# Kernel tuning notes

Hardware: AMD Instinct MI355X
Metric: run time of the kernel (lower is better)

## Reference

```python
import math
import jax, jax.numpy as jnp
from jax import lax

D_MODEL = 1024
BATCH = 32
SEQ = 256
DEPTH = 4
DEC_BATCH = 4
DEC_SEQ = 1024

GRID_W = 64
MIX_W = 512
HG_HEADS = 4
HG_DK = 128
HG_DV = MIX_W // HG_HEADS
HG_CHUNK = 16
ML_HEADS = 4
ML_DK = 128
ML_DV = MIX_W // ML_HEADS
ML_CHUNK = 64
MB_HEADS = 8
MB_HEADDIM = MIX_W // MB_HEADS
MB_DINNER = MIX_W
MB_GROUPS = 2
MB_DSTATE = 64
MB_CONV = 3
MB_XBC = MB_DINNER + 2 * MB_GROUPS * MB_DSTATE
MB_CHUNK = 64
D_FF = 2816
N_BRANCH = 3
N_MOD = 9
ALPHA = (2 * DEPTH) ** 0.25
BETA = (8 * DEPTH) ** -0.25
LN_EPS = 1e-5
RMS_EPS = 1e-6
IN_SIZES = (HG_HEADS * HG_DK, HG_HEADS * HG_DV, HG_HEADS * HG_DV, 2 * HG_HEADS * HG_DK,
            ML_HEADS * ML_DK, ML_HEADS * ML_DK, ML_HEADS * ML_DV, ML_HEADS * ML_DV, 2 * ML_HEADS, 2 * ML_HEADS,
            MB_DINNER, MB_XBC, 2 * MB_HEADS, N_BRANCH * D_MODEL)
D_IN = sum(IN_SIZES)


def _split_points():
    pts, acc = [], 0
    for s in IN_SIZES[:-1]:
        acc += s
        pts.append(acc)
    return pts


def _causal(t):
    return jnp.tril(jnp.ones((t, t), dtype=bool))


def _layernorm(x, g, b):
    xf = x.astype(jnp.float32)
    mu = jnp.mean(xf, -1, keepdims=True)
    var = jnp.mean(jnp.square(xf - mu), -1, keepdims=True)
    return ((xf - mu) * lax.rsqrt(var + LN_EPS) * g + b).astype(x.dtype)


def _head_rms(x, g):
    xf = x.astype(jnp.float32)
    y = xf * lax.rsqrt(jnp.mean(xf * xf, -1, keepdims=True) + RMS_EPS)
    return y.reshape(x.shape[0], x.shape[1], -1) * g


def _modulate(x, shift, scale):
    return x * (1 + scale) + shift


def _swiglu(x, w_gu, w_down):
    a, b = jnp.split(jnp.einsum('bld,df->blf', x, w_gu), 2, axis=-1)
    return jnp.einsum('blf,fd->bld', jax.nn.silu(a) * b, w_down)


def _dwconv(x, w, b):
    out = lax.conv_general_dilated(x, w[:, None, :], window_strides=(1,), padding='SAME',
                                   dimension_numbers=('NWC', 'WIO', 'NWC'),
                                   feature_group_count=x.shape[-1])
    return out + b


def _state_scan(decay, contrib, s0):
    def step(s, dc):
        d, cn = dc
        return d * s + cn, s
    s_fin, s_in = lax.scan(step, s0, (jnp.moveaxis(decay, 1, 0), jnp.moveaxis(contrib, 1, 0)))
    return jnp.moveaxis(s_in, 0, 1), s_fin


def _bidir(scan_fn, args_f, args_b, state):
    y_f, s_f = scan_fn(*args_f, tuple(s[:, 0] for s in state))
    y_b, s_b = scan_fn(*(jnp.flip(a, 1) for a in args_b), tuple(s[:, 1] for s in state))
    return y_f + jnp.flip(y_b, 1), tuple(jnp.stack([a, b], axis=1) for a, b in zip(s_f, s_b))


def _hgrn2_scan(q, k, v, logf, state):
    (s0,) = state
    bsz, seq, h, dk = q.shape
    t = HG_CHUNK
    n = seq // t
    q, k, logf = [a.astype(jnp.float32).reshape(bsz, n, t, h, dk) for a in (q, k, logf)]
    v = v.astype(jnp.float32).reshape(bsz, n, t, h, HG_DV)
    b = jnp.cumsum(logf, axis=2)
    b_last = b[:, :, -1]
    e = b[:, :, :, None] - b[:, :, None, :]
    e = jnp.where(_causal(t)[:, :, None, None], e, -jnp.inf)
    att = jnp.einsum('bnthk,bnshk,bntshk->bntsh', q, k, jnp.exp(e))
    o = jnp.einsum('bntsh,bnshv->bnthv', att, v)
    contrib = jnp.einsum('bnshk,bnshv->bnhkv', k * jnp.exp(b_last[:, :, None] - b), v)
    s_in, s_fin = _state_scan(jnp.exp(b_last)[..., None], contrib, s0.astype(jnp.float32))
    o = o + jnp.einsum('bnthk,bnhkv->bnthv', q * jnp.exp(b), s_in)
    return o.reshape(bsz, seq, h, HG_DV), (s_fin,)


def _mlstm_scan(q, k, v, ig, logf, state):
    c0, n0, m0 = state
    bsz, seq, h, dk = q.shape
    t = ML_CHUNK
    n = seq // t
    q, k = [a.astype(jnp.float32).reshape(bsz, n, t, h, dk) for a in (q, k)]
    v = v.astype(jnp.float32).reshape(bsz, n, t, h, ML_DV)
    ig, logf = [a.astype(jnp.float32).reshape(bsz, n, t, h) for a in (ig, logf)]
    b = jnp.cumsum(logf, axis=2)
    b_last = b[:, :, -1]
    g = b_last[:, :, None] - b + ig
    g_max = jnp.max(g, axis=2)
    wg = jnp.exp(g - g_max[:, :, None])
    c_loc = jnp.einsum('bnsh,bnshk,bnshv->bnhkv', wg, k, v)
    n_loc = jnp.einsum('bnsh,bnshk->bnhk', wg, k)

    def step(carry, inp):
        cm, nm, mm = carry
        bl, gm, cl, nl = inp
        m_new = jnp.maximum(bl + mm, gm)
        a = jnp.exp(bl + mm - m_new)
        s = jnp.exp(gm - m_new)
        return (a[..., None, None] * cm + s[..., None, None] * cl, a[..., None] * nm + s[..., None] * nl, m_new), (cm, nm, mm)

    xs = tuple(jnp.moveaxis(a, 1, 0) for a in (b_last, g_max, c_loc, n_loc))
    init = (c0.astype(jnp.float32), n0.astype(jnp.float32), m0.astype(jnp.float32))
    (c_f, n_f, m_f), (c_in, n_in, m_in) = lax.scan(step, init, xs)
    c_in, n_in, m_in = [jnp.moveaxis(a, 0, 1) for a in (c_in, n_in, m_in)]
    bt = jnp.swapaxes(b, 2, 3)
    it = jnp.swapaxes(ig, 2, 3)
    dlog = jnp.where(_causal(t), bt[..., :, None] - bt[..., None, :] + it[..., None, :], -jnp.inf)
    m_inter = bt + m_in[..., None]
    m_t = jnp.maximum(m_inter, jnp.max(dlog, -1))
    s = jnp.exp(dlog - m_t[..., None]) * jnp.einsum('bnthk,bnshk->bnhts', q, k)
    w_inter = jnp.exp(m_inter - m_t)
    num = (jnp.einsum('bnhts,bnshv->bnthv', s, v)
           + jnp.swapaxes(w_inter, 2, 3)[..., None] * jnp.einsum('bnthk,bnhkv->bnthv', q, c_in))
    den = jnp.sum(s, -1) + w_inter * jnp.einsum('bnthk,bnhk->bnht', q, n_in)
    den = jnp.maximum(jnp.abs(den), jnp.exp(-m_t))
    hout = num / jnp.swapaxes(den, 2, 3)[..., None]
    return hout.reshape(bsz, seq, h, ML_DV), (c_f, n_f, m_f)


def _ssd_scan(x, dt, la, bm, cm, state):
    (h0,) = state
    bsz, seq, h, p = x.shape
    t = MB_CHUNK
    n = seq // t
    x = x.astype(jnp.float32).reshape(bsz, n, t, h, p)
    dt = dt.reshape(bsz, n, t, h)
    bm = bm.astype(jnp.float32).reshape(bsz, n, t, h, MB_DSTATE)
    cm = cm.astype(jnp.float32).reshape(bsz, n, t, h, MB_DSTATE)
    a = jnp.cumsum(la.reshape(bsz, n, t, h), axis=2)
    a_last = a[:, :, -1]
    at = jnp.swapaxes(a, 2, 3)
    seg = jnp.where(_causal(t), at[..., :, None] - at[..., None, :], -jnp.inf)
    xdt = x * dt[..., None]
    cb = jnp.einsum('bnthd,bnshd->bnhts', cm, bm)
    y = jnp.einsum('bnhts,bnshp->bnthp', jnp.exp(seg) * cb, xdt)
    contrib = jnp.einsum('bnshd,bnshp->bnhpd', bm * jnp.exp(a_last[:, :, None] - a)[..., None], xdt)
    h_in, h_fin = _state_scan(jnp.exp(a_last)[..., None, None], contrib, h0.astype(jnp.float32))
    y = y + jnp.einsum('bnthd,bnhpd->bnthp', cm * jnp.exp(a)[..., None], h_in)
    return y.reshape(bsz, seq, h, p), (h_fin,)


def _token_mixer(hin, p, states):
    bsz, seq = hin.shape[0], hin.shape[1]
    u = jnp.einsum('bld,de->ble', hin, p['w_in'])
    (hq, hi, hg, hf, mq, mk, mv, mo, mi, mf, mz, mxbc, mdt, bg) = jnp.split(u, _split_points(), axis=-1)
    hg_s, ml_c, ml_n, ml_m, mb_s = states

    lb = p['hg_lb']
    q = jax.nn.silu(hq).reshape(bsz, seq, HG_HEADS, HG_DK)
    iv = hi.reshape(bsz, seq, HG_HEADS, HG_DV)
    fpre = hf.astype(jnp.float32).reshape(bsz, seq, 2, HG_HEADS, HG_DK)
    logf = jnp.logaddexp(jnp.log(lb), jnp.log1p(-lb) + jax.nn.log_sigmoid(fpre))
    kk = (1.0 - lb) * jax.nn.sigmoid(-fpre)
    o_hg, hg_new = _bidir(_hgrn2_scan, (q, kk[:, :, 0], iv, logf[:, :, 0]),
                          (q, kk[:, :, 1], iv, logf[:, :, 1]), (hg_s,))
    y_hg = _head_rms(o_hg, p['hg_norm_g']) * jax.nn.silu(hg.astype(jnp.float32))

    qm = mq.reshape(bsz, seq, ML_HEADS, ML_DK)
    km = mk.reshape(bsz, seq, ML_HEADS, ML_DK) * (ML_DK ** -0.5)
    vm = mv.reshape(bsz, seq, ML_HEADS, ML_DV)
    gb = p['ml_gate_b']
    ig = mi.astype(jnp.float32).reshape(bsz, seq, 2, ML_HEADS) + gb[0]
    lf = jax.nn.log_sigmoid(mf.astype(jnp.float32).reshape(bsz, seq, 2, ML_HEADS) + gb[1])
    h_ml, ml_new = _bidir(_mlstm_scan, (qm, km, vm, ig[:, :, 0], lf[:, :, 0]),
                          (qm, km, vm, ig[:, :, 1], lf[:, :, 1]), (ml_c, ml_n, ml_m))
    y_ml = _head_rms(h_ml, p['ml_norm_g']) * jax.nn.sigmoid(mo.astype(jnp.float32))

    xbc = jax.nn.silu(_dwconv(mxbc, p['mb_conv_w'], p['mb_conv_b']))
    mx, mb_b, mb_c = jnp.split(xbc, [MB_DINNER, MB_DINNER + MB_GROUPS * MB_DSTATE], axis=-1)
    mx = mx.reshape(bsz, seq, MB_HEADS, MB_HEADDIM)
    rep = MB_HEADS // MB_GROUPS
    mb_b = jnp.repeat(mb_b.reshape(bsz, seq, MB_GROUPS, MB_DSTATE), rep, axis=2)
    mb_c = jnp.repeat(mb_c.reshape(bsz, seq, MB_GROUPS, MB_DSTATE), rep, axis=2)
    dt = jax.nn.softplus(mdt.astype(jnp.float32).reshape(bsz, seq, 2, MB_HEADS) + p['mb_dt_bias'])
    la = dt * -jnp.exp(p['mb_a_log'].astype(jnp.float32))
    y_mb, mb_new = _bidir(_ssd_scan, (mx, dt[:, :, 0], la[:, :, 0], mb_b, mb_c),
                          (mx, dt[:, :, 1], la[:, :, 1], mb_b, mb_c), (mb_s,))
    y_mb = y_mb + p['mb_d'][:, None] * mx
    y_mb = _head_rms((y_mb.reshape(bsz, seq, MB_DINNER) * jax.nn.silu(mz.astype(jnp.float32)))[:, :, None], p['mb_norm_g'])

    br = jnp.stack([y_hg, y_ml, y_mb], axis=2).astype(hin.dtype)
    proj = jnp.einsum('blcr,crd->blcd', br, p['w_branch'])
    gates = jax.nn.sigmoid(bg.reshape(bsz, seq, N_BRANCH, D_MODEL))
    y = jnp.einsum('blcd,de->ble', gates * proj, p['w_out'])
    return y, (hg_new[0], ml_new[0], ml_new[1], ml_new[2], mb_new[0])


def _layer(x, mod, p, states):
    sh1, sc1, g1, sh2, sc2, g2, sh3, sc3, g3 = jnp.split(mod, N_MOD, axis=-1)
    x = _layernorm(ALPHA * x + 0.5 * g1 * _swiglu(_modulate(x, sh1, sc1), p['ffn_w_gu'][0], p['ffn_w_down'][0]),
                   p['ln_g'][0], p['ln_b'][0])
    y, new_states = _token_mixer(_modulate(x, sh2, sc2), p, states)
    x = _layernorm(ALPHA * x + g2 * y, p['ln_g'][1], p['ln_b'][1])
    x = _layernorm(ALPHA * x + 0.5 * g3 * _swiglu(_modulate(x, sh3, sc3), p['ffn_w_gu'][1], p['ffn_w_down'][1]),
                   p['ln_g'][2], p['ln_b'][2])
# ... rest of the reference not shown
```

## Files before the change

kernel.hip:

```cpp
#include <hip/hip_runtime.h>
#include <hip/hip_cooperative_groups.h>
#include <cstdio>
namespace cg = cooperative_groups;

typedef __attribute__((ext_vector_type(8))) short bf16x8;
typedef __attribute__((ext_vector_type(4))) float f32x4;
typedef unsigned short u16;

constexpr int D = 1024, TCTX = 8192, TT = 12288, DFF = 2816, DIN = 8992, DINP = 9216;
constexpr int HQ = 0, HI = 512, HGO = 1024, HF = 1536, MQ = 2560, MK = 3072, MV = 3584, MO = 4096, MI = 4608, MF = 4616,
              MZ = 4624, MXBC = 5136, MDT = 5904, BG = 5920;
constexpr float ALPHA = 1.681792830507429f;
constexpr int NTHR = 512, NW = 8;
constexpr int LDS_BYTES = 163840;

constexpr size_t OFF_CTR = 0;
constexpr size_t OFF_BAR = 256;
constexpr size_t OFF_LNCNT = 16384;
constexpr size_t CTL_BYTES = 32768;
constexpr size_t OFF_XBUF = CTL_BYTES;
constexpr size_t OFF_WGU = OFF_XBUF + (size_t)TT * 4 * 8;
constexpr size_t OFF_WDN = OFF_WGU + (size_t)2 * 5632 * 1024 * 2;
constexpr size_t OFF_WIN = OFF_WDN + (size_t)2 * 1024 * 2816 * 2;
constexpr size_t OFF_WBR = OFF_WIN + (size_t)DINP * 1024 * 2;
// ... 645 lines not shown
    EpiResidLn E{(u16*)(p.ws + OFF_X), p.out, (u16*)(p.ws + OFF_XM), MOD + (size_t)l * 5 * 9216, goff, gs,
                 p.in[11] + (size_t)(l * 3 + lni) * D, p.in[12] + (size_t)(l * 3 + lni) * D, MOD + (size_t)ml * 5 * 9216, shoff, final_ ? 0 : 1,
                 (unsigned long long*)(p.ws + OFF_XBUF), (unsigned*)(p.ws + OFF_LNCNT), 32u * (unsigned)(l * 3 + lni + 1)};
    pg8::gemm_phase((LAS unsigned char*)smem, g, S, E);
    convert_on_idle(p, l, lni == 0 ? 0 : (lni == 1 ? 2 : 3), smem);
}
__device__ __forceinline__ void phase_inproj(const Params& p, int l, unsigned char* smem) {
    pg8::Gemm g{(const u16*)(p.ws + OFF_XM), (const u16*)(p.ws + OFF_WIN + (size_t)(l & 1) * WSET), 1024};
    pg8::Sched S; S.init(48, 36, (int)gridDim.x, fresh_bid(), 0);
    EpiU E{(u16*)(p.ws + OFF_U), (const float*)(p.ws + OFF_LBS) + l * 1024};
    pg8::gemm_phase((LAS unsigned char*)smem, g, S, E);
}
__device__ __forceinline__ void phase_branch(const Params& p, int l, unsigned char* smem) {
    pg8::Gemm g{(const u16*)(p.ws + OFF_Y), (const u16*)(p.ws + OFF_WBR + (size_t)(l & 1) * WSET), 512};
    pg8::Sched S; S.init(48, 4, (int)gridDim.x, fresh_bid(), 1);
    EpiBranch E{(const u16*)(p.ws + OFF_U), (u16*)(p.ws + OFF_Z), (u16*)(p.ws + OFF_G)};
    pg8::gemm_phase((LAS unsigned char*)smem, g, S, E);
    convert_on_idle(p, l, 1, smem);
}

__device__ __forceinline__ float conv_xbc(const u16* U, int t0, int L, int pos, int c, float w0, float w1, float w2, float bias) {
    const u16* base = U + (size_t)t0 * DINP + MXBC + c;
    float m1 = bf2f(base[(size_t)pos * DINP]);
    float m0 = pos > 0 ? bf2f(base[(size_t)(pos - 1) * DINP]) : 0.f;
    float m2 = pos + 1 < L ? bf2f(base[(size_t)(pos + 1) * DINP]) : 0.f;
    return silu(w0 * m0 + w1 * m1 + w2 * m2 + bias);
}

#define WL128(j, v, coff) { const int ch_ = tid + (j) * 256, i_ = ch_ >> 4, cc_ = ch_ & 15; const int pos_ = dir ? (L - 1 - (cbase + i_)) : (cbase + i_); \
    v = *(const uint4*)(U + (size_t)(t0 + pos_) * DINP + (coff) + cc_ * 8); }
#define WS128(j, v, dst) { const int ch_ = tid + (j) * 256, i_ = ch_ >> 4, cc_ = ch_ & 15; *(uint4*)((dst) + i_ * 136 + cc_ * 8) = v; }
#define WL64(j, v, coff) { const int ch_ = tid + (j) * 256, i_ = ch_ >> 3, cc_ = ch_ & 7; const int pos_ = dir ? (L - 1 - (cbase + i_)) : (cbase + i_); \
    v = *(const uint4*)(U + (size_t)(t0 + pos_) * DINP + (coff) + cc_ * 8); }
#define WL64G(j, v, base, stride, coff) { const int ch_ = tid + (j) * 256, i_ = ch_ >> 3, cc_ = ch_ & 7; const int pos_ = dir ? (L - 1 - (cbase + i_)) : (cbase + i_); \
    v = *(const uint4*)((base) + (size_t)(t0 + pos_) * (stride) + (coff) + cc_ * 8); }
#define WS64(j, v, dst) { const int ch_ = tid + (j) * 256, i_ = ch_ >> 3, cc_ = ch_ & 7; *(uint4*)((dst) + i_ * 136 + cc_ * 8) = v; }
#define WST64(j, v) { const int ch_ = tid + (j) * 256, i_ = ch_ >> 3, cc_ = ch_ & 7; _Pragma("unroll") for (int e_ = 0; e_ < 8; ++e_) Vts[(cc_ * 8 + e_) * 72 + (i_ ^ (cc_ << 3))] = get16(v, e_); }

template <int MX>
__device__ __forceinline__ void scan_item(const Params& p, int l, int sq, int dir, int h, int vhalf, unsigned char* smem) {
    constexpr int DK = (MX == 2) ? 64 : 128;
    constexpr int NKT = DK / 32;
    const int tid = fresh_tid() & 255, lane = tid & 63, w = tid >> 6, wm = w >> 1, wn = w & 1, lr = lane & 15, lq = lane >> 4;
    u16* Qs = (u16*)smem;
    u16* Ks = Qs + 64 * 136;
    u16* Kts = Ks + 64 * 136;
    u16* Vts = Kts + 128 * 72;
    u16* Sts = Vts + 64 * 72;
    float* fa = (float*)(Sts + 64 * 136);
    u16* ATT = (MX == 2) ? (Kts + 64 * 72) : Ks;
    float* scal = (float*)(Vts + 64);
    float* rowv = fa, *colv = fa + 64, *rsv = fa + 128, *kwv = fa + 192;
    float* f256 = fa + 256, *f320 = fa + 320, *f384 = fa + 384;

    const bool lat = sq >= 32;
    const int bidx = lat ? sq - 32 : sq;
    const int t0 = lat ? TCTX + bidx * 1024 : sq * 256;
    const int L = lat ? 1024 : 256;
    const int nchunk = L >> 6;
    const u16* U = (const u16*)(p.ws + OFF_U);
    u16* O = (u16*)(p.ws + OFF_O) + (size_t)(MX * 2 + dir) * TT * 512;
    const int NH = (MX == 2) ? 8 : 4;
    const size_t sidx = ((size_t)(bidx * 4 + l) * 2 + dir) * NH + h;

    f32x4 S[2][NKT];
    if (lat) {
        if (MX == 2) {
            const float* sp = p.in[6] + sidx * 4096;
#pragma unroll
            for (int mi = 0; mi < 2; ++mi)
#pragma unroll
                for (int ni = 0; ni < NKT; ++ni)
#pragma unroll
                    for (int r = 0; r < 4; ++r) {
                        int v = wm * 32 + mi * 16 + lq * 4 + r, k = wn * (DK / 2) + ni * 16 + lr;
                        S[mi][ni][r] = sp[v * 64 + k];
                    }
        } else {
            const float* sp = (MX == 0 ? p.in[2] : p.in[3]) + sidx * 16384;
#pragma unroll
            for (int mi = 0; mi < 2; ++mi)
#pragma unroll
                for (int ni = 0; ni < NKT; ++ni) {
                    int v = vhalf * 64 + wm * 32 + mi * 16 + lq * 4, k = wn * (DK / 2) + ni * 16 + lr;
                    float4 t = *(const float4*)(sp + k * 128 + v);
                    S[mi][ni] = (f32x4){t.x, t.y, t.z, t.w};
                }
        }
    } else {
#pragma unroll
        for (int mi = 0; mi < 2; ++mi)
#pragma unroll
            for (int ni = 0; ni < NKT; ++ni) S[mi][ni] = (f32x4){0.f, 0.f, 0.f, 0.f};
    }
    float mcar = 0.f, gb_i = 0.f, gb_f = 0.f;
    if (MX == 1) {
        if (lat) mcar = p.in[5][sidx];
        gb_i = p.in[18][((l * 2 + 0) * 2 + dir) * 4 + h];
        gb_f = p.in[18][((l * 2 + 1) * 2 + dir) * 4 + h];
        if (tid < 128) f384[tid] = lat ? p.in[4][sidx * 128 + tid] : 0.f;
    }
    float dtb = 0.f, aexp = 0.f;
    if (MX == 2) {
        dtb = p.in[22][(l * 2 + dir) * 8 + h];
        aexp = expf(p.in[23][(l * 2 + dir) * 8 + h]);
    }
    if (MX != 0) {
#pragma unroll
        for (int mi = 0; mi < 2; ++mi)
#pragma unroll
            for (int ni = 0; ni < NKT; ++ni) {
                const int k = wn * (DK / 2) + ni * 16 + lr;
#pragma unroll
                for (int r = 0; r < 4; ++r) Sts[(wm * 32 + mi * 16 + lq * 4 + r) * 136 + k] = f2bf(S[mi][ni][r]);
            }
    }
    __syncthreads();

    unsigned sink = 0u;
    for (int c = 0; c < nchunk; ++c) {
        float a_dec = 1.f, m_next = 0.f;
        const int cbase = c * 64;
        if (MX == 0) {
            uint4 rf0, rf1, rf2, rf3, rq0, rq1, rq2, rq3, rv0, rv1;
            const int cf_ = HF + dir * 512 + h * 128, cq_ = HQ + h * 128, cv_ = HI + h * 128 + vhalf * 64;
            WL128(0, rf0, cf_) WL128(1, rf1, cf_) WL128(2, rf2, cf_) WL128(3, rf3, cf_)
            WL128(0, rq0, cq_) WL128(1, rq1, cq_) WL128(2, rq2, cq_) WL128(3, rq3, cq_)
            WL64(0, rv0, cv_) WL64(1, rv1, cv_)
            if (c + 1 < nchunk) {
                const int i_ = tid >> 2, q4 = tid & 3;
                const int posn = dir ? (L - 1 - (cbase + 64 + i_)) : (cbase + 64 + i_);
                const volatile u16* rowp = (const volatile u16*)(U + (size_t)(t0 + posn) * DINP);
                int c0, c1 = -1;
                if (MX == 0) {
                        c0 = (q4 < 2) ? (HF + dir * 512 + h * 128 + q4 * 64) : (HQ + h * 128 + (q4 - 2) * 64);
                        if (q4 == 0) c1 = HI + h * 128 + vhalf * 64;
                } else if (MX == 1) {
                        c0 = (q4 < 2) ? (MQ + h * 128 + q4 * 64) : (MK + h * 128 + (q4 - 2) * 64);
                        if (q4 == 0) c1 = MV + h * 128 + vhalf * 64;
                        if (q4 == 1) c1 = MI;
                } else {
                        const int g_ = h >> 2;
                        c0 = (q4 == 0) ? (MXBC + 640 + g_ * 64) : (q4 == 1) ? (MXBC + 512 + g_ * 64) : (q4 == 2) ? (MXBC + h * 64) : (MDT + dir * 8 + h);
                        if (q4 < 3) c1 = c0 + 63;
                }
                sink += rowp[c0];
                if (c1 >= 0) sink += rowp[c1];
            }
            WS128(0, rf0, Ks) WS128(1, rf1, Ks) WS128(2, rf2, Ks) WS128(3, rf3, Ks)
            WS128(0, rq0, Qs) WS128(1, rq1, Qs) WS128(2, rq2, Qs) WS128(3, rq3, Qs)
            WST64(0, rv0) WST64(1, rv1)
            __syncthreads();
            const int k = tid & 127, half = tid >> 7;
            float run = 0.f;
#pragma unroll 8
            for (int j = 0; j < 32; ++j) run += bf2f(Ks[(half * 32 + j) * 136 + k]);
            (half ? f384 : f256)[k] = run;
            __syncthreads();
            const float t0v = f256[k], t1v = f384[k];
            const float e1 = __expf(t1v);
            float r = half ? 0.f : -t0v;
            float kt8[8];
#pragma unroll
            for (int j = 0; j < 32; ++j) {
                const int i = half * 32 + j;
                const float lf = bf2f(Ks[i * 136 + k]);
                r += lf;
                const float kk = 1.f - __expf(lf);
                const float er = __expf(fminf(fmaxf(r, -80.f), 80.f)), ier = __builtin_amdgcn_rcpf(er);
                const float q = bf2f(Qs[i * 136 + k]);
                Qs[i * 136 + k] = f2bf(q * er);
                Ks[i * 136 + k] = f2bf(kk * ier);
                kt8[j & 7] = kk * ier * e1;
                if ((j & 7) == 7) *(uint4*)(Kts + k * 72 + (i - 7)) = make_uint4(pack2(kt8[0], kt8[1]), pack2(kt8[2], kt8[3]), pack2(kt8[4], kt8[5]), pack2(kt8[6], kt8[7]));
            }
        } else if (MX == 1) {
            uint4 rq0, rq1, rq2, rq3, rk0, rk1, rk2, rk3, rv0, rv1;
            float g_i = 0.f, g_f = 0.f;
            if (w == 0) {
                const int pos = dir ? (L - 1 - (cbase + lane)) : (cbase + lane);
                const u16* rowp = U + (size_t)(t0 + pos) * DINP;
                g_i = bf2f(rowp[MI + dir * 4 + h]);
                g_f = bf2f(rowp[MF + dir * 4 + h]);
            }
            const int cq_ = MQ + h * 128, ck_ = MK + h * 128, cv_ = MV + h * 128 + vhalf * 64;
            WL128(0, rq0, cq_) WL128(1, rq1, cq_) WL128(2, rq2, cq_) WL128(3, rq3, cq_)
            WL128(0, rk0, ck_) WL128(1, rk1, ck_) WL128(2, rk2, ck_) WL128(3, rk3, ck_)
            WL64(0, rv0, cv_) WL64(1, rv1, cv_)
        if (c + 1 < nchunk) {
            const int i_ = tid >> 2, q4 = tid & 3;
            const int posn = dir ? (L - 1 - (cbase + 64 + i_)) : (cbase + 64 + i_);
            const volatile u16* rowp = (const volatile u16*)(U + (size_t)(t0 + posn) * DINP);
            int c0, c1 = -1;
            if (MX == 0) {
                c0 = (q4 < 2) ? (HF + dir * 512 + h * 128 + q4 * 64) : (HQ + h * 128 + (q4 - 2) * 64);
                if (q4 == 0) c1 = HI + h * 128 + vhalf * 64;
            } else if (MX == 1) {
                c0 = (q4 < 2) ? (MQ + h * 128 + q4 * 64) : (MK + h * 128 + (q4 - 2) * 64);
                if (q4 == 0) c1 = MV + h * 128 + vhalf * 64;
                if (q4 == 1) c1 = MI;
            } else {
                const int g_ = h >> 2;
                c0 = (q4 == 0) ? (MXBC + 640 + g_ * 64) : (q4 == 1) ? (MXBC + 512 + g_ * 64) : (q4 == 2) ? (MXBC + h * 64) : (MDT + dir * 8 + h);
                if (q4 < 3) c1 = c0 + 63;
            }
            sink += rowp[c0];
            if (c1 >= 0) sink += rowp[c1];
        }
            if (w == 0) {
                const int i = lane;
                float ig = g_i + gb_i;
                float xf = g_f + gb_f;
                float b = -__logf(1.f + __expf(-xf));
#pragma unroll
                for (int o = 1; o < 64; o <<= 1) { float t = __shfl_up(b, o); if (lane >= o) b += t; }
                float u = ig - b;
                float pm = u;
#pragma unroll
                for (int o = 1; o < 64; o <<= 1) { float t = __shfl_up(pm, o); if (lane >= o) pm = fmaxf(pm, t); }
                float blast = __shfl(b, 63), pmlast = __shfl(pm, 63);
                float gmax = blast + pmlast;
                float mnew = fmaxf(blast + mcar, gmax);
                float mt = b + fmaxf(mcar, pm);
                rowv[i] = b - mt; colv[i] = u - 2.4260151319598084f; rsv[i] = __expf(b + mcar - mt);
                kwv[i] = __expf(blast + u - mnew) * 0.08838834764831845f; f256[i] = __expf(-mt);
                if (lane == 0) { scal[0] = __expf(blast + mcar - mnew); scal[1] = mnew; }
            }
            WS128(0, rq0, Qs) WS128(1, rq1, Qs) WS128(2, rq2, Qs) WS128(3, rq3, Qs)
            WS128(0, rk0, Ks) WS128(1, rk1, Ks) WS128(2, rk2, Ks) WS128(3, rk3, Ks)
            WST64(0, rv0) WST64(1, rv1)
            __syncthreads();
            a_dec = scal[0]; m_next = scal[1];
            {
                const int k = tid & 127, half = tid >> 7;
#pragma unroll
                for (int j8 = 0; j8 < 4; ++j8) {
                    const int i0 = half * 32 + j8 * 8;
                    float kt8[8];
#pragma unroll
                    for (int e = 0; e < 8; ++e) kt8[e] = bf2f(Ks[(i0 + e) * 136 + k]) * kwv[i0 + e];
                    *(uint4*)(Kts + k * 72 + i0) = make_uint4(pack2(kt8[0], kt8[1]), pack2(kt8[2], kt8[3]), pack2(kt8[4], kt8[5]), pack2(kt8[6], kt8[7]));
                }
            }
        } else {
            const int g = h >> 2;
            const u16* XBC = (const u16*)(p.ws + OFF_Z);
            float g_dt = 0.f;
            if (w == 0) {
                const int pos = dir ? (L - 1 - (cbase + lane)) : (cbase + lane);
                g_dt = bf2f(U[(size_t)(t0 + pos) * DINP + MDT + dir * 8 + h]);
            }
            uint4 rc0, rc1, rb0, rb1, rx0, rx1;
            WL64G(0, rc0, XBC, 768, 640 + g * 64) WL64G(1, rc1, XBC, 768, 640 + g * 64)
            WL64G(0, rb0, XBC, 768, 512 + g * 64) WL64G(1, rb1, XBC, 768, 512 + g * 64)
            WL64G(0, rx0, XBC, 768, h * 64) WL64G(1, rx1, XBC, 768, h * 64)
            if (c + 1 < nchunk) {
                const int i_ = tid >> 2, q4 = tid & 3;
                const int posn = dir ? (L - 1 - (cbase + 64 + i_)) : (cbase + 64 + i_);
                const volatile u16* xr_ = (const volatile u16*)(XBC + (size_t)(t0 + posn) * 768);
                const volatile u16* ur_ = (const volatile u16*)(U + (size_t)(t0 + posn) * DINP);
                if (q4 == 0) sink += xr_[640 + g * 64];
                else if (q4 == 1) sink += xr_[512 + g * 64];
                else if (q4 == 2) sink += xr_[h * 64];
                else sink += ur_[MDT + dir * 8 + h];
            }
            if (w == 0) {
                const int i = lane;
                float dt = g_dt + dtb;
                dt = (dt > 20.f) ? dt : __logf(1.f + __expf(dt));
                float a = -dt * aexp;
#pragma unroll
                for (int o = 1; o < 64; o <<= 1) { float t = __shfl_up(a, o); if (lane >= o) a += t; }
                float alast = __shfl(a, 63);
                rowv[i] = a; colv[i] = -a; rsv[i] = __expf(a); kwv[i] = __expf(alast - a); f256[i] = dt;
                if (lane == 0) { scal[0] = __expf(alast); scal[1] = 0.f; }
            }
            WS64(0, rc0, Qs) WS64(1, rc1, Qs)
            WS64(0, rb0, Ks) WS64(1, rb1, Ks)
            __syncthreads();
            a_dec = scal[0];
            {
#pragma unroll
                for (int j = 0; j < 2; ++j) {
                    const int ch_ = tid + j * 256, i_ = ch_ >> 3, cc_ = ch_ & 7;
                    const float dti = f256[i_];
                    const uint4 xv = j ? rx1 : rx0;
#pragma unroll
                    for (int e = 0; e < 8; ++e) Vts[(cc_ * 8 + e) * 72 + (i_ ^ (cc_ << 3))] = f2bf(bf2f(get16(xv, e)) * dti);
                }
                const int ch = tid & 63, grp = tid >> 6;
#pragma unroll
                for (int j8 = 0; j8 < 2; ++j8) {
                    const int i0 = grp * 16 + j8 * 8;
                    float kt8[8];
#pragma unroll
                    for (int e = 0; e < 8; ++e) kt8[e] = bf2f(Ks[(i0 + e) * 136 + ch]) * kwv[i0 + e];
                    *(uint4*)(Kts + ch * 72 + i0) = make_uint4(pack2(kt8[0], kt8[1]), pack2(kt8[2], kt8[3]), pack2(kt8[4], kt8[5]), pack2(kt8[6], kt8[7]));
                }
            }
        }
        __syncthreads();
        const bool s_zero = (!lat) && (c == 0);
        if (MX == 0 && !s_zero) {
#pragma unroll
            for (int mi = 0; mi < 2; ++mi)
#pragma unroll
                for (int ni = 0; ni < NKT; ++ni) {
                    const int k = wn * (DK / 2) + ni * 16 + lr;
                    const float sc = __expf(f256[k]);
#pragma unroll
                    for (int r = 0; r < 4; ++r) {
                        const int v = wm * 32 + mi * 16 + lq * 4 + r;
                        Sts[v * 136 + k] = f2bf(S[mi][ni][r] * sc);
                    }
                }
            __syncthreads();
        }
        if (MX == 1) {
            const int t = tid >> 2, part = tid & 3;
            float sacc = 0.f;
#pragma unroll
            for (int j = 0; j < 4; ++j) {
                const uint4 qv = *(const uint4*)(Qs + t * 136 + part * 32 + j * 8);
                {
                    const float4 n0 = *(const float4*)(f384 + part * 32 + j * 8), n1 = *(const float4*)(f384 + part * 32 + j * 8 + 4);
                    sacc += bf2f(get16(qv, 0)) * n0.x + bf2f(get16(qv, 1)) * n0.y + bf2f(get16(qv, 2)) * n0.z + bf2f(get16(qv, 3)) * n0.w
                          + bf2f(get16(qv, 4)) * n1.x + bf2f(get16(qv, 5)) * n1.y + bf2f(get16(qv, 6)) * n1.z + bf2f(get16(qv, 7)) * n1.w;
                }
            }
            sacc += __shfl_xor(sacc, 1); sacc += __shfl_xor(sacc, 2);
            if (part == 0) f320[t] = sacc;
        }
        f32x4 att[2][2], o[2][2];
#pragma unroll
        for (int a = 0; a < 2; ++a)
#pragma unroll
            for (int b = 0; b < 2; ++b) { att[a][b] = (f32x4){0.f, 0.f, 0.f, 0.f}; o[a][b] = (f32x4){0.f, 0.f, 0.f, 0.f}; }
        mma_nt<2, 2>(att, Qs + (wm * 32) * 136, 136, Ks + (wn * 32) * 136, 136, DK, lane);
        if (!s_zero) mma_nt<2, 2>(o, Sts + (wn * 32) * 136, 136, Qs + (wm * 32) * 136, 136, DK, lane);
        if (MX != 0) {
#pragma unroll
            for (int ti = 0; ti < 2; ++ti) {
                const float sc = rsv[wm * 32 + ti * 16 + lr];
#pragma unroll
                for (int vi = 0; vi < 2; ++vi)
#pragma unroll
                    for (int r = 0; r < 4; ++r) o[vi][ti][r] *= sc;
            }
        }
        if (MX != 2) __syncthreads();
#pragma unroll
        for (int mi = 0; mi < 2; ++mi)
#pragma unroll
            for (int ni = 0; ni < 2; ++ni)
#pragma unroll
                for (int r = 0; r < 4; ++r) {
                    const int t = wm * 32 + mi * 16 + lq * 4 + r, s = wn * 32 + ni * 16 + lr;
                    float val = 0.f;
                    if (s <= t) {
                        val = att[mi][ni][r];
                        if (MX != 0) val *= __expf(rowv[t] + colv[s]);
                    }
                    ATT[t * 72 + s] = f2bf(val);
                }
        __syncthreads();
        mma_nt<2, 2, true, false>(o, Vts + (wn * 32) * 72, 72, ATT + (wm * 32) * 72, 72, 64, lane, wn * 32, 0);
        __builtin_amdgcn_sched_barrier(0);
        if (MX == 1) {
            {
                const int t = tid >> 2, part = tid & 3;
                float sacc = 0.f;
#pragma unroll
                for (int j = 0; j < 2; ++j) {
                    const uint4 av = *(const uint4*)(ATT + t * 72 + part * 16 + j * 8);
#pragma unroll
                    for (int e = 0; e < 8; ++e) sacc += bf2f(get16(av, e));
                }
                sacc += __shfl_xor(sacc, 1); sacc += __shfl_xor(sacc, 2);
                if (part == 0) {
                    float den = sacc + rsv[t] * f320[t];
                    f320[t] = fmaxf(fabsf(den), f256[t]);
                }
            }
        }
        __builtin_amdgcn_sched_barrier(0);
        {
            f32x4 Sn[2][NKT];
#pragma unroll
            for (int mi = 0; mi < 2; ++mi)
#pragma unroll
                for (int ni = 0; ni < NKT; ++ni) Sn[mi][ni] = (f32x4){0.f, 0.f, 0.f, 0.f};
            mma_nt<2, NKT, true, false>(Sn, Vts + (wm * 32) * 72, 72, Kts + (wn * (DK / 2)) * 72, 72, 64, lane, wm * 32, 0);
#pragma unroll
            for (int mi = 0; mi < 2; ++mi)
#pragma unroll
                for (int ni = 0; ni < NKT; ++ni) {
                    const int k = wn * (DK / 2) + ni * 16 + lr;
                    const float dec = (MX == 0) ? __expf(f256[k] + f384[k]) : a_dec;
#pragma unroll
                    for (int r = 0; r < 4; ++r) S[mi][ni][r] = dec * S[mi][ni][r] + Sn[mi][ni][r];
                }
        }
        if (MX != 0) {
#pragma unroll
            for (int mi = 0; mi < 2; ++mi)
#pragma unroll
                for (int ni = 0; ni < NKT; ++ni) {
                    const int k = wn * (DK / 2) + ni * 16 + lr;
#pragma unroll
                    for (int r = 0; r < 4; ++r) Sts[(wm * 32 + mi * 16 + lq * 4 + r) * 136 + k] = f2bf(S[mi][ni][r]);
                }
        }
        __builtin_amdgcn_sched_barrier(0);
        if (MX == 1) {
            {
                const int k = tid >> 1, part = tid & 1;
                float sacc = 0.f;
#pragma unroll
                for (int j = 0; j < 4; ++j) {
                    const uint4 kv = *(const uint4*)(Kts + k * 72 + part * 32 + j * 8);
#pragma unroll
                    for (int e = 0; e < 8; ++e) sacc += bf2f(get16(kv, e));
                }
                sacc += __shfl_xor(sacc, 1);
                if (part == 0) f384[k] = a_dec * f384[k] + sacc;
            }
            __syncthreads();
        }
#pragma unroll
        for (int ti = 0; ti < 2; ++ti) {
            const int t = wm * 32 + ti * 16 + lr;
            const int pos = dir ? (L - 1 - (c * 64 + t)) : (c * 64 + t);
            const float inv = (MX == 1) ? 1.f / f320[t] : 1.f;
#pragma unroll
            for (int vi = 0; vi < 2; ++vi) {
                const int v = wn * 32 + vi * 16 + lq * 4;
                const int col = (MX == 2) ? (h * 64 + v) : (h * 128 + vhalf * 64 + v);
                *(uint2*)(O + (size_t)(t0 + pos) * 512 + col) = make_uint2(pack2(o[vi][ti][0] * inv, o[vi][ti][1] * inv), pack2(o[vi][ti][2] * inv, o[vi][ti][3] * inv));
            }
        }
        if (MX == 1) mcar = m_next;
        __syncthreads();
    }
    if (sink == 0x7fffdeadu) ((volatile unsigned*)(p.ws + OFF_CTR))[60] = sink;
    if (!lat) {
        const int o0 = TT * D;
        if (MX == 0 || MX == 1) {
            float* dst = p.out + o0 + (MX == 0 ? 0 : 16777216) + sidx * 16384;
#pragma unroll
            for (int mi = 0; mi < 2; ++mi)
#pragma unroll
                for (int ni = 0; ni < NKT; ++ni) {
                    int v = vhalf * 64 + wm * 32 + mi * 16 + lq * 4, k = wn * (DK / 2) + ni * 16 + lr;
                    *(float4*)(dst + k * 128 + v) = make_float4(S[mi][ni][0], S[mi][ni][1], S[mi][ni][2], S[mi][ni][3]);
                }
            if (MX == 1 && vhalf == 0) {
                if (tid < 128) p.out[o0 + 2 * 16777216 + sidx * 128 + tid] = f384[tid];
                if (tid == 0) p.out[o0 + 2 * 16777216 + 131072 + sidx] = mcar;
            }
        } else {
            float* dst = p.out + o0 + 2 * 16777216 + 131072 + 1024 + sidx * 4096;
#pragma unroll
            for (int mi = 0; mi < 2; ++mi)
#pragma unroll
                for (int ni = 0; ni < NKT; ++ni)
#pragma unroll
                    for (int r = 0; r < 4; ++r) {
                        int v = wm * 32 + mi * 16 + lq * 4 + r, k = wn * (DK / 2) + ni * 16 + lr;
                        dst[v * 64 + k] = S[mi][ni][r];
                    }
        }
    }
    __syncthreads();
}

__device__ __forceinline__ void phase_scan(const Params& p, int l, unsigned char* smem) {
    int* ctr = (int*)(p.ws + OFF_CTR) + l;
    int* qslot = (int*)((u16*)smem + 2 * 64 * 136 + 128 * 72 + 72 + 64);
    const int grp = fresh_tid() >> 8;
    unsigned char* gsm = smem + grp * 81920;
    for (;;) {
        if (fresh_tid() == 0) *qslot = atomicAdd(ctr, 1);
        __syncthreads();
        const int pr = *qslot;
        __syncthreads();
        if (pr >= 864) break;
        const int idx = 2 * pr + grp;
        int mx, sq, r2;
        if (idx < 192) { mx = idx / 64; int r = idx % 64; sq = 32 + r / 16; r2 = r % 16; }
        else { int j = idx - 192; mx = j / 512; int r = j % 512; sq = r / 16; r2 = r % 16; }
        const int dir = r2 >> 3;
        if (mx == 0) scan_item<0>(p, l, sq, dir, (r2 >> 1) & 3, r2 & 1, gsm);
        else if (mx == 1) scan_item<1>(p, l, sq, dir, (r2 >> 1) & 3, r2 & 1, gsm);
        else scan_item<2>(p, l, sq, dir, r2 & 7, 0, gsm);
    }
}

__device__ __forceinline__ void phase_conv(const Params& p, int l) {
    const u16* U = (const u16*)(p.ws + OFF_U);
    u16* XBC = (u16*)(p.ws + OFF_Z);
    const float* cw = p.in[20] + (size_t)l * 3 * 768;
    const float* cb = p.in[21] + (size_t)l * 768;
    const int tid = fresh_tid();
    const int cstride = gridDim.x * NTHR;
    for (int task0 = fresh_bid() * NTHR + tid; task0 < TT * 96; task0 += 2 * cstride) {
        uint4 x0[2], x1[2], x2[2]; int tokv[2], c0v[2]; bool okv[2];
#pragma unroll
        for (int r = 0; r < 2; ++r) {
            const int task = task0 + r * cstride;
            okv[r] = task < TT * 96;
            const int tk = okv[r] ? task : task0;
            const int tok = tk / 96, c0 = (tk - tok * 96) * 8;
            tokv[r] = tok; c0v[r] = c0;
            int L, pos;
            if (tok < TCTX) { L = 256; pos = tok & 255; } else { L = 1024; pos = (tok - TCTX) & 1023; }
            const u16* ur = U + (size_t)tok * DINP + MXBC + c0;
            x1[r] = *(const uint4*)ur;
            x0[r] = make_uint4(0, 0, 0, 0); x2[r] = make_uint4(0, 0, 0, 0);
            if (pos > 0) x0[r] = *(const uint4*)(ur - DINP);
            if (pos + 1 < L) x2[r] = *(const uint4*)(ur + DINP);
        }
#pragma unroll
        for (int r = 0; r < 2; ++r) {
            if (!okv[r]) continue;
            const int c0 = c0v[r];
            float y[8];
#pragma unroll
            for (int j = 0; j < 8; ++j) {
                const int c = c0 + j;
                y[j] = silu(cw[c] * bf2f(get16(x0[r], j)) + cw[768 + c] * bf2f(get16(x1[r], j)) + cw[1536 + c] * bf2f(get16(x2[r], j)) + cb[c]);
            }
            *(uint4*)(XBC + (size_t)tokv[r] * 768 + c0) = make_uint4(pack2(y[0], y[1]), pack2(y[2], y[3]), pack2(y[4], y[5]), pack2(y[6], y[7]));
        }
    }
}

struct PostIn { uint4 a0f, a0b, a1f, a1b, a2f, a2b, g0, g1, g2, xcv; };
__device__ __forceinline__ PostIn post_load(const u16* U, const u16* O, const u16* XBC, int tok, int c0) {
    PostIn q;
    const u16* ur = U + (size_t)tok * DINP;
    q.a0f = *(const uint4*)(O + ((size_t)0 * TT + tok) * 512 + c0); q.a0b = *(const uint4*)(O + ((size_t)1 * TT + tok) * 512 + c0);
    q.a1f = *(const uint4*)(O + ((size_t)2 * TT + tok) * 512 + c0); q.a1b = *(const uint4*)(O + ((size_t)3 * TT + tok) * 512 + c0);
    q.a2f = *(const uint4*)(O + ((size_t)4 * TT + tok) * 512 + c0); q.a2b = *(const uint4*)(O + ((size_t)5 * TT + tok) * 512 + c0);
    q.g0 = *(const uint4*)(ur + HGO + c0); q.g1 = *(const uint4*)(ur + MO + c0); q.g2 = *(const uint4*)(ur + MZ + c0);
    q.xcv = *(const uint4*)(XBC + (size_t)tok * 768 + c0);
    return q;
}
__device__ __forceinline__ void post_compute(const Params& p, int l, const PostIn& q, u16* Y, int tok, int c0) {
#pragma unroll
    for (int mx = 0; mx < 2; ++mx) {
        const uint4 af = mx ? q.a1f : q.a0f, ab = mx ? q.a1b : q.a0b, gt = mx ? q.g1 : q.g0;
        float ov[8]; float ss = 0.f;
#pragma unroll
        for (int j = 0; j < 8; ++j) { ov[j] = bf2f(get16(af, j)) + bf2f(get16(ab, j)); ss += ov[j] * ov[j]; }
#pragma unroll
        for (int o = 8; o >= 1; o >>= 1) ss += __shfl_xor(ss, o);
        const float rs = rsqrtf(ss * (1.f / 128.f) + 1e-6f);
        const float* ng = (mx == 0 ? p.in[17] : p.in[19]) + (size_t)l * 512 + c0;
        float y[8];
#pragma unroll
        for (int j = 0; j < 8; ++j) {
            float gv = bf2f(get16(gt, j));
            y[j] = ov[j] * rs * ng[j] * (mx == 0 ? silu(gv) : sigm(gv));
        }
        *(uint4*)(Y + ((size_t)mx * TT + tok) * 512 + c0) = make_uint4(pack2(y[0], y[1]), pack2(y[2], y[3]), pack2(y[4], y[5]), pack2(y[6], y[7]));
    }
    {
        const float dsk = p.in[24][l * 8 + (c0 >> 6)];
        float z[8]; float ss = 0.f;
#pragma unroll
        for (int j = 0; j < 8; ++j) {
            float xc = bf2f(get16(q.xcv, j));
            float yv = bf2f(get16(q.a2f, j)) + bf2f(get16(q.a2b, j)) + dsk * xc;
            z[j] = yv * silu(bf2f(get16(q.g2, j)));
            ss += z[j] * z[j];
        }
#pragma unroll
        for (int o = 32; o >= 1; o >>= 1) ss += __shfl_xor(ss, o);
        const float rs = rsqrtf(ss * (1.f / 512.f) + 1e-6f);
        const float* ng = p.in[25] + (size_t)l * 512 + c0;
        float y[8];
#pragma unroll
        for (int j = 0; j < 8; ++j) y[j] = z[j] * rs * ng[j];
        *(uint4*)(Y + ((size_t)2 * TT + tok) * 512 + c0) = make_uint4(pack2(y[0], y[1]), pack2(y[2], y[3]), pack2(y[4], y[5]), pack2(y[6], y[7]));
    }
}
__device__ __forceinline__ void phase_post(const Params& p, int l) {
    const u16* U = (const u16*)(p.ws + OFF_U);
    const u16* O = (const u16*)(p.ws + OFF_O);
    const u16* XBC = (const u16*)(p.ws + OFF_Z);
    u16* Y = (u16*)(p.ws + OFF_Y);
    const int tid_ = fresh_tid(); const int lane = tid_ & 63, w = tid_ >> 6;
    const int c0 = lane * 8;
// ... 73 lines not shown
```

Baseline: 4.991 ms.

## Split HGRN decay prefix across thread halves and swap output MMA orientation

```diff
diff --git a/kernel.hip b/kernel.hip
--- a/kernel.hip
+++ b/kernel.hip
@@ -821,27 +821,38 @@
             WST64(0, rv0) WST64(1, rv1)
             __syncthreads();
             const int k = tid & 127, half = tid >> 7;
-            float run = 0.f;
-#pragma unroll 8
-            for (int j = 0; j < 32; ++j) run += bf2f(Ks[(half * 32 + j) * 136 + k]);
+            float run = 0.f, run16 = 0.f;
+#pragma unroll
+            for (int j = 0; j < 32; ++j) { run += bf2f(Ks[(half * 32 + j) * 136 + k]); if (j == 15) run16 = run; }
             (half ? f384 : f256)[k] = run;
+            fa[half * 128 + k] = run16;
             __syncthreads();
             const float t0v = f256[k], t1v = f384[k];
             const float e1 = __expf(t1v);
-            float r = half ? 0.f : -t0v;
+            const int g_ = vhalf, sub = half;
+            const int ooff = g_ ? -81920 : 81920;
+            u16* Qo = (u16*)((unsigned char*)Qs + ooff);
+            u16* Ko = (u16*)((unsigned char*)Ks + ooff);
+            u16* Kto = (u16*)((unsigned char*)Kts + ooff);
+            float r = (g_ ? 0.f : -t0v) + (sub ? fa[g_ * 128 + k] : 0.f);
             float kt8[8];
 #pragma unroll
-            for (int j = 0; j < 32; ++j) {
-                const int i = half * 32 + j;
+            for (int j = 0; j < 16; ++j) {
+                const int i = g_ * 32 + sub * 16 + j;
                 const float lf = bf2f(Ks[i * 136 + k]);
                 r += lf;
                 const float kk = 1.f - __expf(lf);
                 const float er = __expf(fminf(fmaxf(r, -80.f), 80.f)), ier = __builtin_amdgcn_rcpf(er);
                 const float q = bf2f(Qs[i * 136 + k]);
-                Qs[i * 136 + k] = f2bf(q * er);
-                Ks[i * 136 + k] = f2bf(kk * ier);
+                const u16 qv = f2bf(q * er), kv = f2bf(kk * ier);
+                Qs[i * 136 + k] = qv; Qo[i * 136 + k] = qv;
+                Ks[i * 136 + k] = kv; Ko[i * 136 + k] = kv;
                 kt8[j & 7] = kk * ier * e1;
-                if ((j & 7) == 7) *(uint4*)(Kts + k * 72 + (i - 7)) = make_uint4(pack2(kt8[0], kt8[1]), pack2(kt8[2], kt8[3]), pack2(kt8[4], kt8[5]), pack2(kt8[6], kt8[7]));
+                if ((j & 7) == 7) {
+                    const uint4 pk = make_uint4(pack2(kt8[0], kt8[1]), pack2(kt8[2], kt8[3]), pack2(kt8[4], kt8[5]), pack2(kt8[6], kt8[7]));
+                    *(uint4*)(Kts + k * 72 + (i - 7)) = pk;
+                    *(uint4*)(Kto + k * 72 + (i - 7)) = pk;
+                }
             }
         } else if (MX == 1) {
             uint4 rq0, rq1, rq2, rq3, rk0, rk1, rk2, rk3, rv0, rv1;
@@ -991,11 +1002,8 @@
 #pragma unroll
             for (int j = 0; j < 4; ++j) {
                 const uint4 qv = *(const uint4*)(Qs + t * 136 + part * 32 + j * 8);
-                {
-                    const float4 n0 = *(const float4*)(f384 + part * 32 + j * 8), n1 = *(const float4*)(f384 + part * 32 + j * 8 + 4);
-                    sacc += bf2f(get16(qv, 0)) * n0.x + bf2f(get16(qv, 1)) * n0.y + bf2f(get16(qv, 2)) * n0.z + bf2f(get16(qv, 3)) * n0.w
-                          + bf2f(get16(qv, 4)) * n1.x + bf2f(get16(qv, 5)) * n1.y + bf2f(get16(qv, 6)) * n1.z + bf2f(get16(qv, 7)) * n1.w;
-                }
+#pragma unroll
+                for (int e = 0; e < 8; ++e) sacc += bf2f(get16(qv, e)) * f384[part * 32 + j * 8 + e];
             }
             sacc += __shfl_xor(sacc, 1); sacc += __shfl_xor(sacc, 2);
             if (part == 0) f320[t] = sacc;
@@ -1006,16 +1014,16 @@
 #pragma unroll
             for (int b = 0; b < 2; ++b) { att[a][b] = (f32x4){0.f, 0.f, 0.f, 0.f}; o[a][b] = (f32x4){0.f, 0.f, 0.f, 0.f}; }
         mma_nt<2, 2>(att, Qs + (wm * 32) * 136, 136, Ks + (wn * 32) * 136, 136, DK, lane);
-        if (!s_zero) mma_nt<2, 2>(o, Sts + (wn * 32) * 136, 136, Qs + (wm * 32) * 136, 136, DK, lane);
+        if (!s_zero) mma_nt<2, 2>(o, Qs + (wm * 32) * 136, 136, Sts + (wn * 32) * 136, 136, DK, lane);
         if (MX != 0) {
 #pragma unroll
-            for (int ti = 0; ti < 2; ++ti) {
-                const float sc = rsv[wm * 32 + ti * 16 + lr];
-#pragma unroll
-                for (int vi = 0; vi < 2; ++vi)
-#pragma unroll
-                    for (int r = 0; r < 4; ++r) o[vi][ti][r] *= sc;
-            }
+            for (int mi = 0; mi < 2; ++mi)
+#pragma unroll
+                for (int r = 0; r < 4; ++r) {
+                    const float sc = rsv[wm * 32 + mi * 16 + lq * 4 + r];
+#pragma unroll
+                    for (int ni = 0; ni < 2; ++ni) o[mi][ni][r] *= sc;
+                }
         }
         if (MX != 2) __syncthreads();
 #pragma unroll
@@ -1033,7 +1041,7 @@
                     ATT[t * 72 + s] = f2bf(val);
                 }
         __syncthreads();
-        mma_nt<2, 2, true, false>(o, Vts + (wn * 32) * 72, 72, ATT + (wm * 32) * 72, 72, 64, lane, wn * 32, 0);
+        mma_nt<2, 2, false, true>(o, ATT + (wm * 32) * 72, 72, Vts + (wn * 32) * 72, 72, 64, lane, 0, wn * 32);
         __builtin_amdgcn_sched_barrier(0);
         if (MX == 1) {
             {
@@ -1097,17 +1105,19 @@
             __syncthreads();
         }
 #pragma unroll
-        for (int ti = 0; ti < 2; ++ti) {
-            const int t = wm * 32 + ti * 16 + lr;
-            const int pos = dir ? (L - 1 - (c * 64 + t)) : (c * 64 + t);
-            const float inv = (MX == 1) ? 1.f / f320[t] : 1.f;
-#pragma unroll
-            for (int vi = 0; vi < 2; ++vi) {
-                const int v = wn * 32 + vi * 16 + lq * 4;
-                const int col = (MX == 2) ? (h * 64 + v) : (h * 128 + vhalf * 64 + v);
-                *(uint2*)(O + (size_t)(t0 + pos) * 512 + col) = make_uint2(pack2(o[vi][ti][0] * inv, o[vi][ti][1] * inv), pack2(o[vi][ti][2] * inv, o[vi][ti][3] * inv));
-            }
-        }
+        for (int mi = 0; mi < 2; ++mi)
+#pragma unroll
+            for (int r = 0; r < 4; ++r) {
+                const int t = wm * 32 + mi * 16 + lq * 4 + r;
+                const int pos = dir ? (L - 1 - (c * 64 + t)) : (c * 64 + t);
+                const float inv = (MX == 1) ? 1.f / f320[t] : 1.f;
+#pragma unroll
+                for (int ni = 0; ni < 2; ++ni) {
+                    const int v = wn * 32 + ni * 16 + lr;
+                    const int col = (MX == 2) ? (h * 64 + v) : (h * 128 + vhalf * 64 + v);
+                    O[(size_t)(t0 + pos) * 512 + col] = f2bf(o[mi][ni][r] * inv);
+                }
+            }
         if (MX == 1) mcar = m_next;
         __syncthreads();
     }
```

After: 4.897 ms. Within noise of the previous version (-1.9%).
